# Optimization experiments

Measured on AMD Instinct MI355X. Metric: run time of the kernel, lower is better.

Reference implementation:

```python
import math
import jax, jax.numpy as jnp
from jax import lax

D_MODEL = 1024
BATCH = 8
SEQ = 8192
DEPTH = 1

GRID_W = 64
CTX_LEN = 256
MIX_WIDTH = D_MODEL
SSM_WIDTH = MIX_WIDTH // 2
SSM_GROUP = 16
SSM_GROUPS = SSM_WIDTH // SSM_GROUP
SSM_STATE = 64
ATTN_WIDTH = MIX_WIDTH - SSM_WIDTH
DIFF_HEADS = 4
DIFF_HEAD_DIM = ATTN_WIDTH // (2 * DIFF_HEADS)
ROT_FREQS = DIFF_HEAD_DIM // 4
ROPE_BASE = 10000.0
IN_WIDTH = SSM_WIDTH + 3 * ATTN_WIDTH
D_FF = 128 * ((8 * D_MODEL // 3 + 127) // 128)
Q_BLOCK = 128
N_MOD = 9
EPS = 1e-6


def rms_norm(x, g):
    xf = x.astype(jnp.float32)
    y = xf * lax.rsqrt(jnp.mean(xf * xf, axis=-1, keepdims=True) + EPS)
    return (y * g.astype(jnp.float32)).astype(x.dtype)


def adaln(h, g, mod, i):
    return rms_norm(h, g) * (1.0 + mod[:, :, 3 * i + 1]) + mod[:, :, 3 * i]


def swiglu(h, w_in, w_out):
    gate, up = jnp.split(h @ w_in, 2, axis=-1)
    return (jax.nn.silu(gate) * up) @ w_out


def axial_rope_tables(rows):
    row = jnp.repeat(jnp.arange(rows, dtype=jnp.float32), GRID_W)
    col = jnp.tile(jnp.arange(GRID_W, dtype=jnp.float32), rows)
    inv_freq = ROPE_BASE ** (-jnp.arange(ROT_FREQS, dtype=jnp.float32) / ROT_FREQS)
    ang = jnp.stack([row[:, None] * inv_freq, col[:, None] * inv_freq], axis=1)
    return jnp.cos(ang), jnp.sin(ang)


def apply_axial_rope(t, cos, sin):
    ts = t.astype(jnp.float32).reshape(*t.shape[:-1], 2, 2, ROT_FREQS)
    x1 = ts[..., 0, :]
    x2 = ts[..., 1, :]
    cb = cos[None, :, None, None]
    sb = sin[None, :, None, None]
    out = jnp.stack([x1 * cb - x2 * sb, x2 * cb + x1 * sb], axis=-2)
    return out.reshape(t.shape).astype(t.dtype)


def cmul(ar, ai, br, bi):
    return ar * br - ai * bi, ar * bi + ai * br


def zoh_discretise(a_re, a_im, log_dt, b_re, b_im):
    dt = jnp.exp(log_dt)[:, None]
    mag = jnp.exp(dt * a_re)
    abar_re = mag * jnp.cos(dt * a_im)
    abar_im = mag * jnp.sin(dt * a_im)
    zr = abar_re - 1.0
    zi = abar_im
    den = a_re * a_re + a_im * a_im
    coef_re = (zr * a_re + zi * a_im) / den
    coef_im = (zi * a_re - zr * a_im) / den
    bbar_re, bbar_im = cmul(coef_re[..., None], coef_im[..., None], b_re, b_im)
    return abar_re, abar_im, bbar_re, bbar_im


def diag_scan(abar_re, abar_im, bu_re, bu_im, reverse):
    length = bu_re.shape[1]
    a_re = jnp.broadcast_to(abar_re, (1, length) + abar_re.shape)
    a_im = jnp.broadcast_to(abar_im, (1, length) + abar_im.shape)

    def combine(e1, e2):
        a1r, a1i, b1r, b1i = e1
        a2r, a2i, b2r, b2i = e2
        ar, ai = cmul(a2r, a2i, a1r, a1i)
        br, bi = cmul(a2r, a2i, b1r, b1i)
        return ar, ai, br + b2r, bi + b2i

    return lax.associative_scan(combine, (a_re, a_im, bu_re, bu_im), axis=1, reverse=reverse)


def s5_readout(h_re, h_im, c_re, c_im):
    return jnp.einsum('blgp,ghp->blgh', h_re, c_re) - jnp.einsum('blgp,ghp->blgh', h_im, c_im)


def s5_bidirectional(u_lat, u_ctx, a_re, a_im, log_dt, b_re, b_im, c_re, c_im, d_skip,
                     w_glu, b_glu, with_ctx_out):
    f32 = jnp.float32
    out_dtype = u_lat.dtype
    u_lat = u_lat.astype(f32)
    u_ctx = u_ctx.astype(f32)
    d_skip = d_skip.astype(f32)
    y_lat = d_skip * u_lat
    y_ctx = d_skip * u_ctx if with_ctx_out else None
    for direction in range(2):
        reverse = direction == 1
        abr, abi, bbr, bbi = zoh_discretise(a_re[direction].astype(f32), a_im[direction].astype(f32),
                                            log_dt[direction].astype(f32),
                                            b_re[direction].astype(f32), b_im[direction].astype(f32))
        cr = c_re[direction].astype(f32)
        ci = c_im[direction].astype(f32)
        buc_r = jnp.einsum('blgh,gph->blgp', u_ctx, bbr)
        buc_i = jnp.einsum('blgh,gph->blgp', u_ctx, bbi)
        _, _, hc_r, hc_i = diag_scan(abr, abi, buc_r, buc_i, reverse)
        end = 0 if reverse else -1
        h0_r = hc_r[:, end][:, None]
        h0_i = hc_i[:, end][:, None]
        bul_r = jnp.einsum('blgh,gph->blgp', u_lat, bbr)
        bul_i = jnp.einsum('blgh,gph->blgp', u_lat, bbi)
        ap_r, ap_i, hl_r, hl_i = diag_scan(abr, abi, bul_r, bul_i, reverse)
        carry_r, carry_i = cmul(ap_r, ap_i, h0_r, h0_i)
        y_lat = y_lat + s5_readout(hl_r + carry_r, hl_i + carry_i, cr, ci)
        if with_ctx_out:
            y_ctx = y_ctx + s5_readout(hc_r, hc_i, cr, ci)

    def glu(y):
        g = jax.nn.gelu(y).reshape(*y.shape[:2], SSM_WIDTH)
        return g * jax.nn.sigmoid(g @ w_glu.astype(f32) + b_glu.astype(f32))

    out_ctx = glu(y_ctx).astype(out_dtype) if with_ctx_out else None
    return glu(y_lat).astype(out_dtype), out_ctx


def diff_softmax_attend(q, k, v, lam):
    s = jnp.einsum('bqhcd,bkhcd->bhcqk', q, k).astype(jnp.float32) * (DIFF_HEAD_DIM ** -0.5)
    p = jax.nn.softmax(s, axis=-1)
    p_diff = p[:, :, 0] - lam * p[:, :, 1]
    return jnp.einsum('bhqk,bkhe->bqhe', p_diff.astype(v.dtype), v)


def differential_attention(q_lat, k_lat, v_lat, q_ctx, k_ctx, v_ctx, lam_q, lam_k, subln_g,
                           lam_init, with_ctx_out):
    f32 = jnp.float32
    lam = (jnp.exp(jnp.sum(lam_q[0].astype(f32) * lam_k[0].astype(f32)))
           - jnp.exp(jnp.sum(lam_q[1].astype(f32) * lam_k[1].astype(f32))) + lam_init)
    B, L = q_lat.shape[:2]
    k_all = jnp.concatenate([k_lat, k_ctx], axis=1)
    v_all = jnp.concatenate([v_lat, v_ctx], axis=1)
    nb = L // Q_BLOCK
    q_blocks = q_lat.reshape(B, nb, Q_BLOCK, DIFF_HEADS, 2, DIFF_HEAD_DIM).swapaxes(0, 1)
    o = lax.map(lambda qb: diff_softmax_attend(qb, k_all, v_all, lam), q_blocks)
    o_lat = o.swapaxes(0, 1).reshape(B, L, DIFF_HEADS, 2 * DIFF_HEAD_DIM)

    def finish(out):
        return (rms_norm(out, subln_g) * (1.0 - lam_init)).reshape(*out.shape[:2], ATTN_WIDTH)

    out_ctx = finish(diff_softmax_attend(q_ctx, k_ctx, v_ctx, lam)) if with_ctx_out else None
    return finish(o_lat), out_ctx


def split_mixer_inputs(p):
    b, n, _ = p.shape
    o1 = SSM_WIDTH
    o2 = o1 + ATTN_WIDTH
    o3 = o2 + ATTN_WIDTH
    u = p[..., :o1].reshape(b, n, SSM_GROUPS, SSM_GROUP)
    q = p[..., o1:o2].reshape(b, n, DIFF_HEADS, 2, DIFF_HEAD_DIM)
    k = p[..., o2:o3].reshape(b, n, DIFF_HEADS, 2, DIFF_HEAD_DIM)
    v = p[..., o3:].reshape(b, n, DIFF_HEADS, 2 * DIFF_HEAD_DIM)
    return u, q, k, v


def hybrid_mixer(h_lat, h_ctx, cos, sin, w_in, w_out, a_re, a_im, log_dt, b_re, b_im, c_re, c_im,
                 d_skip, w_glu, b_glu, lam_q, lam_k, subln_g, lam_init, with_ctx_out):
    u_lat, q_lat, k_lat, v_lat = split_mixer_inputs(h_lat @ w_in)
    u_ctx, q_ctx, k_ctx, v_ctx = split_mixer_inputs(h_ctx @ w_in)
    q_lat = apply_axial_rope(q_lat, cos, sin)
    k_lat = apply_axial_rope(k_lat, cos, sin)
    s_lat, s_ctx = s5_bidirectional(u_lat, u_ctx, a_re, a_im, log_dt, b_re, b_im, c_re, c_im,
                                    d_skip, w_glu, b_glu, with_ctx_out)
    a_lat, a_ctx = differential_attention(q_lat, k_lat, v_lat, q_ctx, k_ctx, v_ctx, lam_q, lam_k,
                                          subln_g, lam_init, with_ctx_out)
    y_lat = jnp.concatenate([s_lat, a_lat], axis=-1) @ w_out
    y_ctx = jnp.concatenate([s_ctx, a_ctx], axis=-1) @ w_out if with_ctx_out else None
    return y_lat, y_ctx


def setup_inputs(seed: int = 0) -> dict:
    key = jax.random.key(seed)
    ks = jax.random.split(key, 26)
    f32 = jnp.float32
    nrm = lambda k, shape, s: jax.random.normal(k, shape, f32) * s
    D, G, P, H = D_MODEL, SSM_GROUPS, SSM_STATE, SSM_GROUP
    a_im0 = math.pi * jnp.arange(P, dtype=f32)
    log_lo, log_hi = math.log(0.001), math.log(0.1)
    return {
        'x': nrm(ks[0], (BATCH, SEQ, D), 1.0),
        'c': nrm(ks[1], (BATCH, D), 1.0),
        'ctx': nrm(ks[2], (BATCH, CTX_LEN, D), 1.0),
        'c_ctx': nrm(ks[3], (D,), 1.0),
        'w_mod': nrm(ks[4], (DEPTH, D, N_MOD * D), 0.5 * D ** -0.5),
        'b_mod': nrm(ks[5], (DEPTH, N_MOD * D), 0.02),
        'norm_g': 1.0 + nrm(ks[6], (DEPTH, 3, D), 0.02),
        'ffn_w_in': nrm(ks[7], (DEPTH, 2, D, 2 * D_FF), D ** -0.5),
        'ffn_w_out': nrm(ks[8], (DEPTH, 2, D_FF, D), D_FF ** -0.5),
        'w_in': nrm(ks[9], (DEPTH, D, IN_WIDTH), D ** -0.5),
        'w_out': nrm(ks[10], (DEPTH, MIX_WIDTH, D), MIX_WIDTH ** -0.5),
        'ssm_a_re': -0.5 + nrm(ks[11], (DEPTH, 2, G, P), 0.01),
        'ssm_a_im': a_im0 + nrm(ks[12], (DEPTH, 2, G, P), 0.01),
        'ssm_log_dt': log_lo + (log_hi - log_lo) * jax.random.uniform(ks[13], (DEPTH, 2, G), f32),
        'ssm_b_re': nrm(ks[14], (DEPTH, 2, G, P, H), (2 * H) ** -0.5),
        'ssm_b_im': nrm(ks[15], (DEPTH, 2, G, P, H), (2 * H) ** -0.5),
        'ssm_c_re': nrm(ks[16], (DEPTH, 2, G, H, P), (2 * P) ** -0.5),
        'ssm_c_im': nrm(ks[17], (DEPTH, 2, G, H, P), (2 * P) ** -0.5),
        'ssm_d': nrm(ks[18], (DEPTH, G, H), 1.0),
        'w_glu': nrm(ks[19], (DEPTH, SSM_WIDTH, SSM_WIDTH), SSM_WIDTH ** -0.5),
        'b_glu': nrm(ks[20], (DEPTH, SSM_WIDTH), 0.02),
        'lam_q': nrm(ks[21], (DEPTH, 2, DIFF_HEAD_DIM), 0.1),
        'lam_k': nrm(ks[22], (DEPTH, 2, DIFF_HEAD_DIM), 0.1),
        'subln_g': 1.0 + nrm(ks[23], (DEPTH, 2 * DIFF_HEAD_DIM), 0.02),
        'final_g': 1.0 + nrm(ks[24], (D,), 0.02),
    }


def reference(x, c, ctx, c_ctx, w_mod, b_mod, norm_g, ffn_w_in, ffn_w_out, w_in, w_out,
              ssm_a_re, ssm_a_im, ssm_log_dt, ssm_b_re, ssm_b_im, ssm_c_re, ssm_c_im, ssm_d,
              w_glu, b_glu, lam_q, lam_k, subln_g, final_g):
    B, L, _ = x.shape
    rows = L // GRID_W
    cos, sin = axial_rope_tables(rows)
    silu_c = jax.nn.silu(c)
    silu_cc = jax.nn.silu(c_ctx)
    for l in range(DEPTH):
        update_ctx = l < DEPTH - 1
        lam_init = 0.8 - 0.6 * math.exp(-0.3 * l)
        mod_lat = (silu_c @ w_mod[l] + b_mod[l]).reshape(B, 1, N_MOD, D_MODEL)
        mod_ctx = (silu_cc @ w_mod[l] + b_mod[l]).reshape(1, 1, N_MOD, D_MODEL)
        x = x + 0.5 * mod_lat[:, :, 2] * swiglu(adaln(x, norm_g[l, 0], mod_lat, 0),
                                                ffn_w_in[l, 0], ffn_w_out[l, 0])
        ctx = ctx + 0.5 * mod_ctx[:, :, 2] * swiglu(adaln(ctx, norm_g[l, 0], mod_ctx, 0),
                                                    ffn_w_in[l, 0], ffn_w_out[l, 0])
        y_lat, y_ctx = hybrid_mixer(adaln(x, norm_g[l, 1], mod_lat, 1),
                                    adaln(ctx, norm_g[l, 1], mod_ctx, 1),
                                    cos, sin, w_in[l], w_out[l], ssm_a_re[l], ssm_a_im[l],
                                    ssm_log_dt[l], ssm_b_re[l], ssm_b_im[l], ssm_c_re[l],
                                    ssm_c_im[l], ssm_d[l], w_glu[l], b_glu[l], lam_q[l], lam_k[l],
                                    subln_g[l], lam_init, update_ctx)
# ... rest of the reference not shown
```

## Files before the change

kernel.hip:

```cpp
#include <hip/hip_runtime.h>
#include <hip/hip_cooperative_groups.h>
#include <cstdio>
#include <cstdint>
namespace cg = cooperative_groups;
namespace pg8 {
#define PG8_LAS __attribute__((address_space(3)))
typedef unsigned short bf16_t;
typedef short bf16x8 __attribute__((ext_vector_type(8)));
typedef float f32x4 __attribute__((ext_vector_type(4)));
typedef unsigned u32x4 __attribute__((ext_vector_type(4)));
constexpr int BM = 256, BK = 64, HALF = 128, HTB = HALF * BK * 2  , STAGE_BYTES = 8 * HTB, NXCD = 8, WGM = 8;

__host__ __device__ __forceinline__ int lds_byte(int r, int c) { const int st = (r >> 4) * 2 + (c >> 5), rr = r & 15, cc = c & 31, ob = rr * 64 + cc * 2; return st * 1024 + (ob ^ (((ob >> 9) & 1) << 5)); }
__host__ __device__ __forceinline__ void stage_rc(int b, int& R, int& C) { const int st = b / 1024, sb = b % 1024, swz = sb ^ (((sb >> 9) & 1) << 5); R = (st >> 1) * 16 + swz / 64; C = (st & 1) * 32 + (swz % 64) / 2; }
__host__ __device__ __forceinline__ int perm32(int rho) { const int n = rho >> 4, i = rho & 15; return 8 * (i >> 2) + 4 * n + (i & 3); }

struct Unit { int pm, pn; };
struct Gemm { const bf16_t* A; const bf16_t* Bt; int M, N, K; };

__device__ __forceinline__ unsigned cvt_pk_bf16(float lo, float hi) { unsigned r; asm volatile("v_cvt_pk_bf16_f32 %0, %1, %2" : "=v"(r) : "v"(lo), "v"(hi)); return r; }
typedef float f32x2 __attribute__((ext_vector_type(2)));
typedef unsigned u32x2 __attribute__((ext_vector_type(2)));
constexpr int ROWS_B = 8448, TILES_B = 33, NROWS = 8 * ROWS_B;

// ... 513 lines not shown
    const double q = r * 0.125, q2 = q * q;
    double sp = -1.0 / 1307674368000.0; sp = sp * q2 + 1.0 / 6227020800.0; sp = sp * q2 - 1.0 / 39916800.0; sp = sp * q2 + 1.0 / 362880.0; sp = sp * q2 - 1.0 / 5040.0; sp = sp * q2 + 1.0 / 120.0; sp = sp * q2 - 1.0 / 6.0; sp = sp * q2 + 1.0;
    double cp = 1.0 / 20922789888000.0; cp = cp * q2 - 1.0 / 87178291200.0; cp = cp * q2 + 1.0 / 479001600.0; cp = cp * q2 - 1.0 / 3628800.0; cp = cp * q2 + 1.0 / 40320.0; cp = cp * q2 - 1.0 / 720.0; cp = cp * q2 + 1.0 / 24.0; cp = cp * q2 - 0.5; cp = cp * q2 + 1.0;
    double ss = sp * q, cc = cp;
#pragma unroll
    for (int i = 0; i < 3; ++i) { const double s2 = 2.0 * ss * cc, c2 = cc * cc - ss * ss; ss = s2; cc = c2; }
    s = ss; c = cc;
}

__device__ __forceinline__ void transpose_item(const float* W, int K, int N, bf16* WT, int mode, LAS float* scr, int item, int lane) {
    const int nblk = N / 32, kb = item / nblk, nb = item % nblk, k0 = 64 * kb, n0 = 32 * nb;
    { const float* wp = W + (size_t)(k0 + (lane >> 5)) * N + n0 + (lane & 31); float v[32];
#pragma unroll
      for (int i = 0; i < 32; ++i) v[i] = wp[(size_t)(2 * i) * N];
#pragma unroll
      for (int i = 0; i < 32; ++i) scr[(2 * i + (lane >> 5)) * 33 + (lane & 31)] = v[i]; }
    LDS_WAIT(); asm volatile("" ::: "memory");
    const int c = lane & 7;
#pragma unroll
    for (int j = 0; j < 4; ++j) { const int n = (lane >> 3) + 8 * j; const LAS float* s = scr + (8 * c) * 33 + n;
        const int src = n0 + n; int drow = src;
        if (mode == 1) { const int up = src >= DFF ? 1 : 0, ff = src - up * DFF; drow = (ff >> 7) * 256 + up * 128 + (ff & 127); }
        else if (mode == 2) { if (src >= 512 && src < 1536) drow = n0 + 2 * (n & 15) + (n >> 4); }
        v4u o; o.x = pk2(s[0 * 33], s[1 * 33]); o.y = pk2(s[2 * 33], s[3 * 33]); o.z = pk2(s[4 * 33], s[5 * 33]); o.w = pk2(s[6 * 33], s[7 * 33]);
        *(v4u*)(WT + (size_t)drow * K + k0 + 8 * c) = o; }
    LDS_WAIT(); asm volatile("" ::: "memory");
}

template <int MODE>
__device__ __forceinline__ void norm_rows16(const float* src, bf16* dstb, float* dstf, const float* g, const float* shift, const float* scale, int lane) {
    f32x4 gs[4], sh[4];
#pragma unroll
    for (int j = 0; j < 4; ++j) { const int cidx = 4 * lane + 256 * j; const f32x4 gv = *(const f32x4*)(g + cidx);
        if (MODE == 0) { const f32x4 sc = *(const f32x4*)(scale + cidx); gs[j] = gv * (sc + 1.0f); sh[j] = *(const f32x4*)(shift + cidx); } else { gs[j] = gv; sh[j] = (f32x4){0.f, 0.f, 0.f, 0.f}; } }
#pragma unroll 2
    for (int r = 0; r < 16; ++r) {
        const f32x4* xr = (const f32x4*)(src + (size_t)r * DM) + lane;
        f32x4 v[4]; float s = 0.f;
#pragma unroll
        for (int j = 0; j < 4; ++j) { v[j] = xr[64 * j]; s += (v[j].x * v[j].x + v[j].y * v[j].y) + (v[j].z * v[j].z + v[j].w * v[j].w); }
        const float rstd = 1.0f / sqrtf(wave_sum(s) * (1.0f / DM) + 1e-6f);
        if (MODE == 0) {
            unsigned long long* o8 = (unsigned long long*)(dstb + (size_t)r * DM) + lane;
#pragma unroll
            for (int j = 0; j < 4; ++j) { const f32x4 y = v[j] * rstd * gs[j] + sh[j]; o8[64 * j] = (unsigned long long)pk2(y.x, y.y) | ((unsigned long long)pk2(y.z, y.w) << 32); }
        } else {
            f32x4* of = (f32x4*)(dstf + (size_t)r * DM) + lane;
#pragma unroll
            for (int j = 0; j < 4; ++j) of[64 * j] = v[j] * rstd * gs[j];
        }
    }
}

__device__ __forceinline__ int crow16(int r, int hi) { return (r & 3) + 8 * (r >> 2) + 4 * hi; }
typedef float f32x2_t __attribute__((ext_vector_type(2))); typedef __bf16 bf16x2_t __attribute__((ext_vector_type(2)));
__device__ __forceinline__ unsigned cvtpk2(float lo, float hi) { f32x2_t v = {lo, hi}; bf16x2_t b = __builtin_convertvector(v, bf16x2_t); return __builtin_bit_cast(unsigned, b); }

template <bool FULL>
__device__ __forceinline__ void s5_unit(LAS unsigned char* lds, int b, int c, int gq, const bf16* U, const float2* ABAR, const bf16* BBT, const bf16* CM,
                                        const float2* HIN, float2* E, const float* dskip, bf16* G, float* YF) {
    int tid_ = threadIdx.x; asm volatile("" : "+v"(tid_));
    const int lane = tid_ & 63, wave = __builtin_amdgcn_readfirstlane(tid_ >> 6);
    const int g = gq * 8 + wave, hi = lane >> 5, r32 = lane & 31;
    LAS unsigned* scr = (LAS unsigned*)(lds + wave * 8704);
    const size_t r0 = (size_t)b * ROWS_B + (size_t)c * 256;
    const bf16* ubase = U + (r0 + r32) * 512 + g * 16 + hi * 8;
    const int ch = lane & 15; const float dv = dskip[g * 16 + ch];
    const size_t obase = (r0 + (lane >> 4) * 4) * 512 + g * 16 + ch;
    LAS unsigned short* yt_l = (LAS unsigned short*)(lds + 69632 + wave * 8192) + ((lane >> 4) * 4) * 16 + ch;
#pragma unroll
    for (int dir = 0; dir < 2; ++dir) {
        const int dg = dir * 32 + g;
        const float2 ab = ABAR[dg * 64 + lane];
        bf16x8 bb[4], cm[4];
#pragma unroll
        for (int blk = 0; blk < 4; ++blk) bb[blk] = *(const bf16x8*)(BBT + ((size_t)(dg * 4 + blk) * 32 + r32) * 16 + hi * 8);
        if (FULL) {
#pragma unroll
            for (int ks = 0; ks < 4; ++ks) cm[ks] = *(const bf16x8*)(CM + ((size_t)dg * 16 + (lane & 15)) * 128 + ks * 32 + (lane >> 4) * 8);
        }
        const size_t sidx = ((((size_t)b * 33 + c) * 32 + g) * 2 + dir) * 64 + lane;
        float hr = 0.f, hm = 0.f;
        if (FULL) { const float2 h0 = HIN[sidx]; hr = h0.x; hm = h0.y; }
#define S5_TB(q) (dir == 0 ? ((q) < 8 ? (q) * 32 : 224) : ((q) < 8 ? (7 - (q)) * 32 : 0))
#define S5_LDU(dst, q) do { _Pragma("unroll") for (int mt = 0; mt < 2; ++mt) _Pragma("unroll") for (int j = 0; j < 4; ++j) dst[mt][j] = U[obase + (size_t)(S5_TB(q) + mt * 16 + j) * 512]; } while (0)
        bf16x8 a_0 = *(const bf16x8*)(ubase + (size_t)S5_TB(0) * 512), a_1 = *(const bf16x8*)(ubase + (size_t)S5_TB(1) * 512), a_2 = *(const bf16x8*)(ubase + (size_t)S5_TB(2) * 512);
        unsigned short u_0[2][4], u_1[2][4], u_2[2][4];
        if (FULL && dir == 1) { S5_LDU(u_0, 0); S5_LDU(u_1, 1); S5_LDU(u_2, 2); }
#pragma unroll 1
        for (int sb = 0; sb < 8; ++sb) {
            const int tb = dir == 0 ? sb * 32 : (7 - sb) * 32;
            const bf16x8 a = a_0; a_0 = a_1; a_1 = a_2; a_2 = *(const bf16x8*)(ubase + (size_t)S5_TB(sb + 3) * 512);
            unsigned short uvv[2][4];
            if (FULL && dir == 1) {
#pragma unroll
                for (int mt = 0; mt < 2; ++mt)
#pragma unroll
                    for (int j = 0; j < 4; ++j) { uvv[mt][j] = u_0[mt][j]; u_0[mt][j] = u_1[mt][j]; u_1[mt][j] = u_2[mt][j]; }
                S5_LDU(u_2, sb + 3);
            }
            const f32x16 z = {};
#pragma unroll
            for (int hf = 0; hf < 2; ++hf) {
                const f32x16 c0 = __builtin_amdgcn_mfma_f32_32x32x16_bf16(a, bb[hf], z, 0, 0, 0), c2 = __builtin_amdgcn_mfma_f32_32x32x16_bf16(a, bb[2 + hf], z, 0, 0, 0);
#pragma unroll
                for (int r = 0; r < 16; ++r) { const int row = crow16(r, hi); scr[row * 68 + hf * 32 + r32] = cvtpk2(c0[r], c2[r]); }
            }
            LDS_WAIT(); asm volatile("" ::: "memory");
#pragma unroll
            for (int half = 0; half < 2; ++half) {
                unsigned v[16];
#pragma unroll
                for (int q = 0; q < 16; ++q) { const int t = dir == 0 ? half * 16 + q : 31 - (half * 16 + q); v[q] = scr[t * 68 + lane]; }
#pragma unroll
                for (int q = 0; q < 16; ++q) { const int t = dir == 0 ? half * 16 + q : 31 - (half * 16 + q);
                    const float re = __uint_as_float(v[q] << 16), im = __uint_as_float(v[q] & 0xffff0000u);
                    const float nr = fmaf(ab.x, hr, fmaf(-ab.y, hm, re)), ni = fmaf(ab.x, hm, fmaf(ab.y, hr, im)); hr = nr; hm = ni;
                    if (FULL) scr[t * 68 + lane] = cvtpk2(hr, hm); }
                asm volatile("" ::: "memory");
            }
            if (FULL) {
                LDS_WAIT(); asm volatile("" ::: "memory");
                f32x4 yt[2];
#pragma unroll
                for (int mt = 0; mt < 2; ++mt) { yt[mt] = (f32x4){0.f, 0.f, 0.f, 0.f};
#pragma unroll
                    for (int ks = 0; ks < 4; ++ks) { const bf16x8 hf8 = *(const LAS bf16x8*)((const LAS unsigned char*)scr + (mt * 16 + (lane & 15)) * 272 + ks * 64 + (lane >> 4) * 16);
                        yt[mt] = __builtin_amdgcn_mfma_f32_16x16x32_bf16(hf8, cm[ks], yt[mt], 0, 0, 0); } }
#pragma unroll
                for (int mt = 0; mt < 2; ++mt)
#pragma unroll
                    for (int j = 0; j < 4; ++j) { LAS unsigned short* yp = yt_l + (tb + mt * 16 + j) * 16;
                        if (dir == 0) *yp = (unsigned short)f2bf(yt[mt][j]);
                        else { const float uv = __uint_as_float((unsigned)uvv[mt][j] << 16); const float yv = __uint_as_float((unsigned)*yp << 16) + yt[mt][j] + dv * uv;
                            const float zz = 1.5957691216057308f * (yv + 0.044715f * yv * yv * yv); *yp = (unsigned short)f2bf(yv * pg8::fast_sigmoid(zz)); } }
                LDS_WAIT(); asm volatile("" ::: "memory");
            }
        }
        if (!FULL) E[sidx] = make_float2(hr, hm);
    }
    if (FULL) {
        LDS_WAIT(); asm volatile("" ::: "memory");
        const LAS unsigned char* yb = (const LAS unsigned char*)(lds + 69632 + wave * 8192);
#pragma unroll
        for (int it = 0; it < 8; ++it) { const int row = it * 32 + (lane >> 1), hf = lane & 1;
            const v4u w = *(const LAS v4u*)(yb + row * 32 + hf * 16);
            *(v4u*)(G + (r0 + row) * 512 + g * 16 + hf * 8) = w; }
        LDS_WAIT(); asm volatile("" ::: "memory");
    }
}

__device__ __forceinline__ void cmulf(float ar, float ai, float br, float bi, float& cr, float& ci) { cr = ar * br - ai * bi; ci = ar * bi + ai * br; }
__device__ __forceinline__ void s5_unit_a(int b, int c, int gq, const bf16* U, const float2* ABAR, const bf16* BBT, float2* E) {
    int tid_ = threadIdx.x; asm volatile("" : "+v"(tid_));
    const int lane = tid_ & 63, wave = __builtin_amdgcn_readfirstlane(tid_ >> 6);
    const int g = gq * 8 + wave, hi = lane >> 5, r32 = lane & 31;
    const size_t r0 = (size_t)b * ROWS_B + (size_t)c * 256;
    const bf16* ubase = U + (r0 + r32) * 512 + g * 16 + hi * 8;
#pragma unroll
    for (int dir = 0; dir < 2; ++dir) {
        const int dg = dir * 32 + g;
        bf16x8 bb[4];
#pragma unroll
        for (int blk = 0; blk < 4; ++blk) bb[blk] = *(const bf16x8*)(BBT + ((size_t)(dg * 4 + blk) * 32 + r32) * 16 + hi * 8);
        float wr[2][16], wi[2][16], a32r[2], a32i[2];
#pragma unroll
        for (int hf = 0; hf < 2; ++hf) {
            const float2 ab = ABAR[dg * 64 + hf * 32 + r32];
            float qr[4], qi[4], orr[4], oi[4];
            qr[0] = 1.f; qi[0] = 0.f; qr[1] = ab.x; qi[1] = ab.y; cmulf(qr[1], qi[1], ab.x, ab.y, qr[2], qi[2]); cmulf(qr[2], qi[2], ab.x, ab.y, qr[3], qi[3]);
            float a4r, a4i; cmulf(qr[2], qi[2], qr[2], qi[2], a4r, a4i);
            orr[0] = 1.f; oi[0] = 0.f; cmulf(a4r, a4i, a4r, a4i, orr[1], oi[1]); cmulf(orr[1], oi[1], orr[1], oi[1], orr[2], oi[2]); cmulf(orr[2], oi[2], orr[1], oi[1], orr[3], oi[3]);
            cmulf(orr[2], oi[2], orr[2], oi[2], a32r[hf], a32i[hf]);
            const bool use4 = dir == 0 ? (hi == 0) : (hi != 0);
            const float br = use4 ? a4r : 1.f, bi = use4 ? a4i : 0.f;
#pragma unroll
            for (int r = 0; r < 16; ++r) { const int jq = dir == 0 ? 3 - (r & 3) : (r & 3), jo = dir == 0 ? 3 - (r >> 2) : (r >> 2);
                float tr, ti; cmulf(qr[jq], qi[jq], orr[jo], oi[jo], tr, ti); cmulf(tr, ti, br, bi, wr[hf][r], wi[hf][r]); }
        }
        float hr[2] = {0.f, 0.f}, hm[2] = {0.f, 0.f};
        bf16x8 a_0 = *(const bf16x8*)(ubase + (size_t)(dir == 0 ? 0 : 224) * 512), a_1 = *(const bf16x8*)(ubase + (size_t)(dir == 0 ? 32 : 192) * 512);
#pragma unroll 1
        for (int sb = 0; sb < 8; ++sb) {
            const bf16x8 a = a_0; a_0 = a_1;
            { const int q = sb + 2 < 8 ? sb + 2 : 7; a_1 = *(const bf16x8*)(ubase + (size_t)(dir == 0 ? q * 32 : (7 - q) * 32) * 512); }
            const f32x16 z = {};
#pragma unroll
            for (int hf = 0; hf < 2; ++hf) {
                const f32x16 cre = __builtin_amdgcn_mfma_f32_32x32x16_bf16(a, bb[hf], z, 0, 0, 0), cim = __builtin_amdgcn_mfma_f32_32x32x16_bf16(a, bb[2 + hf], z, 0, 0, 0);
                float er = 0.f, ei = 0.f;
#pragma unroll
                for (int r = 0; r < 16; ++r) { er = fmaf(wr[hf][r], cre[r], fmaf(-wi[hf][r], cim[r], er)); ei = fmaf(wr[hf][r], cim[r], fmaf(wi[hf][r], cre[r], ei)); }
                er += __shfl_xor(er, 32); ei += __shfl_xor(ei, 32);
                const float nr = fmaf(a32r[hf], hr[hf], fmaf(-a32i[hf], hm[hf], er)), ni = fmaf(a32r[hf], hm[hf], fmaf(a32i[hf], hr[hf], ei));
                hr[hf] = nr; hm[hf] = ni;
            }
        }
        const size_t sidx = ((((size_t)b * 33 + c) * 32 + g) * 2 + dir) * 64 + lane;
        E[sidx] = hi ? make_float2(hr[1], hm[1]) : make_float2(hr[0], hm[0]);
    }
}

typedef GAS unsigned gu32;
#define RLX_AGENT __ATOMIC_RELAXED, __HIP_MEMORY_SCOPE_AGENT
#define XB_TMO      128
#define XB_XCNT(j)  (256  + 64 * (j))
#define XB_XSUB(j)  (1280 + 64 * (j))
#define XB_XGEN(j)  (2304 + 64 * (j))
#define XB_TOP      3328
#define XB_TOPGEN   3392
#define XCD_BAR_WORDS 3456
#define XB_SPIN_CAP (1u << 18)

__device__ __forceinline__ unsigned xb_ld(unsigned* p)              { return __hip_atomic_load(p, __ATOMIC_RELAXED, __HIP_MEMORY_SCOPE_AGENT); }
__device__ __forceinline__ unsigned xb_add(unsigned* p, unsigned v) { return __hip_atomic_fetch_add(p, v, __ATOMIC_RELAXED, __HIP_MEMORY_SCOPE_AGENT); }
__device__ __forceinline__ unsigned xb_xcc_id() { return (unsigned)__builtin_amdgcn_s_getreg((3 << 11) | 20) & 0xFu; }
#define XB_SPIN(cond, bar) do { unsigned _sp = 0; while (cond) { __builtin_amdgcn_s_sleep(1); \
    if ((++_sp & 255u) == 0u) { if (xb_ld(&(bar)[XB_TMO])) break; if (_sp > XB_SPIN_CAP) { atomicAdd(&(bar)[XB_TMO], 1u); break; } } } } while (0)

struct XcdBarrier {
    unsigned* bar; unsigned x;
    volatile LAS unsigned* st;
};

__device__ __forceinline__ XcdBarrier xcd_barrier_post(unsigned* bar, volatile LAS unsigned* st) {
    XcdBarrier b; b.bar = bar; b.x = xb_xcc_id(); b.st = st;
    if (threadIdx.x == 0) (void)xb_add(&bar[XB_XCNT(b.x)], 1u);
    return b;
}
__device__ __forceinline__ void xcd_barrier_complete(unsigned* bar, unsigned x, unsigned& nloc, unsigned& nx) {
    const unsigned G = gridDim.x * gridDim.y * gridDim.z;
    unsigned sum, cnt, mine, sp = 0u;
    for (;;) {
        sum = 0u; cnt = 0u; mine = 0u;
#pragma unroll
        for (unsigned j = 0; j < 16; ++j) { const unsigned c = xb_ld(&bar[XB_XCNT(j)]); sum += c; cnt += (c > 0u) ? 1u : 0u; mine = (j == x) ? c : mine; }
        if (sum == G) break;
        __builtin_amdgcn_s_sleep(1);
        if ((++sp & 255u) == 0u) { if (xb_ld(&bar[XB_TMO])) break; if (sp > XB_SPIN_CAP) { atomicAdd(&bar[XB_TMO], 1u); break; } }
    }
    nloc = mine > 0u ? mine : 1u; nx = cnt > 0u ? cnt : 1u;
}

__device__ __forceinline__ void xcd_barrier(const XcdBarrier& b) {
    asm volatile("s_waitcnt vmcnt(0)" ::: "memory");
    __syncthreads();
    if (threadIdx.x == 0) {
        unsigned* bar = b.bar;
        __builtin_amdgcn_s_waitcnt(0);
        unsigned nloc = b.st[0], nx = b.st[1];
        if (nloc == 0u) { xcd_barrier_complete(bar, b.x, nloc, nx); b.st[0] = nloc; b.st[1] = nx; }
        const unsigned old = xb_add(&bar[XB_XSUB(b.x)], 1u);
        const unsigned gen = old / nloc;
        if (old + 1u == (gen + 1u) * nloc) {
            __builtin_amdgcn_fence(__ATOMIC_RELEASE, "agent");
            asm volatile("s_waitcnt vmcnt(0)" ::: "memory");
            const unsigned og = xb_add(&bar[XB_TOP], 1u);
            const unsigned tg = og / nx;
            if (og + 1u == (tg + 1u) * nx) xb_add(&bar[XB_TOPGEN], 1u);
            else XB_SPIN(xb_ld(&bar[XB_TOPGEN]) == tg, bar);
            __builtin_amdgcn_fence(__ATOMIC_ACQUIRE, "agent");
            xb_add(&bar[XB_XGEN(b.x)], 1u);
            asm volatile("s_waitcnt vmcnt(0)" ::: "memory");
        } else {
            XB_SPIN(xb_ld(&bar[XB_XGEN(b.x)]) == gen, bar);
            __builtin_amdgcn_fence(__ATOMIC_ACQUIRE, "agent");
            asm volatile("s_waitcnt vmcnt(0)" ::: "memory");
        }
    }
    __syncthreads();
}

#ifndef PHMASK
#define PHMASK 0xFFFFF
#endif
#define PH(k) if ((PHMASK >> (k)) & 1)
struct Args { const float* in[25]; float* out; unsigned char* ws; };
__device__ __forceinline__ const float* karg(int i) {
    unsigned off = (unsigned)i * 8u; asm volatile("" : "+s"(off));
    return *(const float* const __attribute__((address_space(4)))*)((const char __attribute__((address_space(4)))*)__builtin_amdgcn_kernarg_segment_ptr() + off);
}

__global__ void __launch_bounds__(NTHR, 2) hymba_fwd(Args a) {
    extern __shared__ __attribute__((aligned(16))) unsigned char lds[];
    cg::grid_group grid = cg::this_grid();
    const int tid = threadIdx.x, lane = tid & 63, wave = __builtin_amdgcn_readfirstlane(tid >> 6);
    const int G = gridDim.x, bx = blockIdx.x;
    const int vcu = (G % 8 == 0) ? (bx % 8) * (G / 8) + bx / 8 : bx;
    const int gw = vcu * NWAVES + wave, NGW = G * NWAVES;
    LAS unsigned char* ldsl = (LAS unsigned char*)lds;
#define KIN(i) karg(i)
#define ws_p ((unsigned char*)karg(26))
#define out_p ((float*)karg(25))
#define x_in KIN(0)
#define cvec KIN(1)
#define ctx KIN(2)
#define c_ctx KIN(3)
#define w_mod KIN(4)
#define b_mod KIN(5)
#define norm_g KIN(6)
#define ffn_w_in KIN(7)
#define ffn_w_out KIN(8)
#define w_in KIN(9)
#define w_out KIN(10)
#define ssm_a_re KIN(11)
#define ssm_a_im KIN(12)
#define ssm_log_dt KIN(13)
#define ssm_b_re KIN(14)
#define ssm_b_im KIN(15)
#define ssm_c_re KIN(16)
#define ssm_c_im KIN(17)
#define ssm_d KIN(18)
#define w_glu KIN(19)
#define b_glu KIN(20)
#define lam_q KIN(21)
#define lam_k KIN(22)
#define subln_g KIN(23)
#define final_g KIN(24)
#define MISC ((float*)(ws_p + WS_CTL))
#define MOD ((float*)(ws_p + WS_MOD))
#define ABAR ((float2*)(ws_p + WS_ABAR))
#define APOW ((float2*)(ws_p + WS_APOW))
#define BBT ((bf16*)(ws_p + WS_BBT))
#define CM ((bf16*)(ws_p + WS_CM))
#define ROPE ((float*)(ws_p + WS_ROPE))
#define W1A ((bf16*)(ws_p + WS_W1A))
#define W1B ((bf16*)(ws_p + WS_W1B))
#define W2A ((bf16*)(ws_p + WS_W2A))
#define W2B ((bf16*)(ws_p + WS_W2B))
#define WIN ((bf16*)(ws_p + WS_WIN))
#define WOUT ((bf16*)(ws_p + WS_WOUT))
#define WGLU ((bf16*)(ws_p + WS_WGLU))
#define EST ((float2*)(ws_p + WS_E))
#define HIN ((float2*)(ws_p + WS_HIN))
#define XC ((float*)(ws_p + WS_XC))
#define XN ((bf16*)(ws_p + WS_XN))
#define SA ((bf16*)(ws_p + WS_XN))
#define ACT ((bf16*)(ws_p + WS_ACT))
#define OATT ((float*)(ws_p + WS_OATT))
#define GB ((bf16*)(ws_p + WS_G))
#define YFB ((float*)(ws_p + WS_OATT + 132 * MiB))
#define BIAS1 ((float*)(ws_p + WS_BIAS1))
#define BIAS2 ((float*)(ws_p + WS_BIAS2))
#define RSS1 ((float*)(ws_p + WS_RSS1))
#define RSS2 ((float*)(ws_p + WS_RSS2))
#define XN2 ((bf16*)(ws_p + WS_U))
#define UB ((bf16*)(ws_p + WS_U))
#define QB ((bf16*)(ws_p + WS_Q))
#define KB ((bf16*)(ws_p + WS_K))
#define VB ((bf16*)(ws_p + WS_V))
    (void)a;
    { volatile LAS unsigned* st0 = (volatile LAS unsigned*)(ldsl + 138240); if (tid < 4) st0[tid] = 0u; }
    __syncthreads();
    XcdBarrier xbar = xcd_barrier_post((unsigned*)(ws_p + WS_BAR), (volatile LAS unsigned*)(ldsl + 138240));
#define GSYNC() xcd_barrier(xbar)

    PH(0) {
        if (bx < 288) {
            LAS float* sl = (LAS float*)ldsl; LAS float* part = (LAS float*)(ldsl + 36864);
            for (int i = tid; i < 9 * DM; i += NTHR) { const float v = i < 8 * DM ? cvec[i] : c_ctx[i - 8 * DM]; sl[i] = v / (1.0f + __expf(-v)); }
            __syncthreads();
            for (int unit = bx; unit < 288; unit += G) {
                const int cl = tid & 31, kg = tid >> 5, k0 = kg * 64; const float* wp = w_mod + (size_t)k0 * NMODV + unit * 32 + cl;
                float acc[9];
#pragma unroll
                for (int i = 0; i < 9; ++i) acc[i] = 0.f;
#pragma unroll 4
                for (int kk = 0; kk < 64; kk += 4) {
                    const float w0 = wp[(size_t)(kk + 0) * NMODV], w1 = wp[(size_t)(kk + 1) * NMODV], w2 = wp[(size_t)(kk + 2) * NMODV], w3 = wp[(size_t)(kk + 3) * NMODV];
#pragma unroll
                    for (int i = 0; i < 9; ++i) { const f32x4 sv = *(const LAS f32x4*)(sl + i * DM + k0 + kk); acc[i] = fmaf(sv.x, w0, fmaf(sv.y, w1, fmaf(sv.z, w2, fmaf(sv.w, w3, acc[i])))); }
                }
#pragma unroll
                for (int i = 0; i < 9; ++i) part[(kg * 9 + i) * 32 + cl] = acc[i];
                __syncthreads();
                if (tid < 288) { const int i = tid >> 5; float sum = 0.f;
#pragma unroll
                    for (int k = 0; k < 16; ++k) sum += part[(k * 9 + i) * 32 + cl];
                    MOD[i * NMODV + unit * 32 + cl] = sum + b_mod[unit * 32 + cl]; }
                __syncthreads();
            }
        }
        __syncthreads();
        {
            LAS float* scr = (LAS float*)(ldsl + wave * 16384);
            constexpr int I_1A = (DM / 64) * (2 * DFF / 32), I_1B = (DFF / 64) * (DM / 32), I_IN = (DM / 64) * (2048 / 32), I_OUT = (DM / 64) * (DM / 32), I_GLU = (512 / 64) * (512 / 32);
            constexpr int NITEMS = 2 * I_1A + 2 * I_1B + I_IN + I_OUT + I_GLU;
            for (int it = gw; it < NITEMS; it += NGW) {
                int r = it;
                if (r < I_1A) { transpose_item(ffn_w_in, DM, 2 * DFF, W1A, 1, scr, r, lane); continue; } r -= I_1A;
                if (r < I_1A) { transpose_item(ffn_w_in + (size_t)DM * 2 * DFF, DM, 2 * DFF, W2A, 1, scr, r, lane); continue; } r -= I_1A;
                if (r < I_1B) { transpose_item(ffn_w_out, DFF, DM, W1B, 0, scr, r, lane); continue; } r -= I_1B;
                if (r < I_1B) { transpose_item(ffn_w_out + (size_t)DFF * DM, DFF, DM, W2B, 0, scr, r, lane); continue; } r -= I_1B;
                if (r < I_IN) { transpose_item(w_in, DM, 2048, WIN, 2, scr, r, lane); continue; } r -= I_IN;
                if (r < I_OUT) { transpose_item(w_out, DM, DM, WOUT, 0, scr, r, lane); continue; } r -= I_OUT;
                transpose_item(w_glu, 512, 512, WGLU, 0, scr, r, lane);
            }
        }
        const int gt = bx * NTHR + tid, NT_ALL = G * NTHR;
        for (int i = gt; i < 2 * 32 * 64; i += NT_ALL) {
            const int p = i & 63, dg = i >> 6;
            const double dt = dexp((double)ssm_log_dt[dg]), are = (double)ssm_a_re[i], aim = (double)ssm_a_im[i];
            double s1, c1, s2, c2; dsincos(dt * aim, s1, c1); dsincos(256.0 * dt * aim, s2, c2);
            const double mag = dexp(dt * are), mag2 = dexp(256.0 * dt * are);
            const double abr = mag * c1, abi = mag * s1;
            ABAR[i] = make_float2((float)abr, (float)abi); APOW[i] = make_float2((float)(mag2 * c2), (float)(mag2 * s2));
            const double zr = abr - 1.0, zi = abi, den = are * are + aim * aim;
            const double cr = (zr * are + zi * aim) / den, ci = (zi * are - zr * aim) / den;
            const float* bre = ssm_b_re + (size_t)i * 16; const float* bim = ssm_b_im + (size_t)i * 16;
            bf16* dre = BBT + ((size_t)(dg * 4 + (p >> 5)) * 32 + (p & 31)) * 16; bf16* dim = BBT + ((size_t)(dg * 4 + 2 + (p >> 5)) * 32 + (p & 31)) * 16;
#pragma unroll
            for (int h = 0; h < 16; ++h) { const double br = (double)bre[h], bi = (double)bim[h]; dre[h] = (bf16)f2bf((float)(cr * br - ci * bi)); dim[h] = (bf16)f2bf((float)(cr * bi + ci * br)); }
        }
        for (int i = gt; i < 2 * 32 * 16 * 64; i += NT_ALL) {
            const int p = i & 63, dgh = i >> 6;
            ((unsigned*)CM)[(size_t)dgh * 64 + p] = pk2(ssm_c_re[i], -ssm_c_im[i]);
        }
        for (int i = gt; i < 128 * 16; i += NT_ALL) {
            const int f = i & 15, pos = i >> 4;
            const double inv = dexp(-(double)f * (9.210340371976182736 / 16.0)); double s, c; dsincos((double)pos * inv, s, c);
            ROPE[2 * i] = (float)c; ROPE[2 * i + 1] = (float)s;
        }
        for (int i = gt; i < NROWS; i += NT_ALL) { RSS1[i] = 0.f; RSS2[i] = 0.f; }
        if (gt == 0) { float s0 = 0.f, s1 = 0.f; for (int d = 0; d < 64; ++d) { s0 += lam_q[d] * lam_k[d]; s1 += lam_q[64 + d] * lam_k[64 + d]; } MISC[0] = expf(s0) - expf(s1) + 0.2f; }
    }
    grid.sync();

#define NORM_PASS(SRC_LAT, SRC_CTX, NIDX, LATONLY) do { int tid_l = threadIdx.x; asm volatile("" : "+v"(tid_l)); const int lane_l = tid_l & 63, gw_l = vcu * NWAVES + __builtin_amdgcn_readfirstlane(tid_l >> 6); \
        for (int it = gw_l; it < NROWS / 16; it += NGW) { const int r0 = it * 16, pm = r0 >> 8, b = pm / TILES_B, jt = pm - b * TILES_B, rl = r0 & 255; \
            if ((LATONLY) && jt == 32) continue; \
            const float* src = jt < 32 ? (SRC_LAT) + ((size_t)b * SEQ + jt * 256 + rl) * DM : (SRC_CTX) + ((size_t)b * CTXL + rl) * DM; \
            const float* mv = MOD + (jt < 32 ? b : 8) * NMODV + 3 * (NIDX) * DM; \
            norm_rows16<0>(src, XN + (size_t)r0 * DM, nullptr, norm_g + (NIDX) * DM, mv, mv + DM, lane_l); } } while (0)

    PH(1) {
        if (bx < 240) {
            const bool isin = bx < 64; const int unit = isin ? bx : bx - 64, N = isin ? 2048 : 2 * DFF, soff = isin ? 3 * DM : 6 * DM;
            const float* W = isin ? w_in : ffn_w_in + (size_t)DM * 2 * DFF; float* BO = isin ? BIAS1 : BIAS2;
            LAS float* sl = (LAS float*)ldsl; LAS float* part = (LAS float*)(ldsl + 36864);
            for (int i = tid; i < 9 * DM; i += NTHR) sl[i] = MOD[(i >> 10) * NMODV + soff + (i & 1023)];
            __syncthreads();
            const int cl = tid & 31, kg = tid >> 5, k0 = kg * 64; const float* wp = W + (size_t)k0 * N + unit * 32 + cl;
            float acc[9];
#pragma unroll
            for (int i = 0; i < 9; ++i) acc[i] = 0.f;
#pragma unroll 4
            for (int kk = 0; kk < 64; kk += 4) {
                const float w0 = wp[(size_t)(kk + 0) * N], w1 = wp[(size_t)(kk + 1) * N], w2 = wp[(size_t)(kk + 2) * N], w3 = wp[(size_t)(kk + 3) * N];
#pragma unroll
                for (int i = 0; i < 9; ++i) { const f32x4 sv = *(const LAS f32x4*)(sl + i * DM + k0 + kk); acc[i] = fmaf(sv.x, w0, fmaf(sv.y, w1, fmaf(sv.z, w2, fmaf(sv.w, w3, acc[i])))); }
            }
#pragma unroll
            for (int i = 0; i < 9; ++i) part[(kg * 9 + i) * 32 + cl] = acc[i];
            __syncthreads();
            if (tid < 288) { const int i = tid >> 5; float sum = 0.f;
#pragma unroll
                for (int k = 0; k < 16; ++k) sum += part[(k * 9 + i) * 32 + cl];
                const int src = unit * 32 + cl; int drow = src;
                if (isin) { if (src >= 512 && src < 1536) drow = unit * 32 + 2 * (cl & 15) + (cl >> 4); }
                else { const int up = src >= DFF ? 1 : 0, ff = src - up * DFF; drow = (ff >> 7) * 256 + up * 128 + (ff & 127); }
                BO[i * N + drow] = sum; }
            __syncthreads();
        }
        NORM_PASS(x_in, ctx, 0, false);
    }
    GSYNC();
    PH(2) { pg8::Gemm g{XN, W1A, NROWS, 2 * DFF, DM}; pg8::TileOrder S; S.init(264, 22, G, bx, 0); pg8::EpiSwiglu E{ACT, DFF, nullptr, nullptr};
      pg8::gemm_phase<pg8::EpiSwiglu, pg8::TileOrder, true, true>(ldsl, g, S, E); }
    GSYNC();
    PH(3) { pg8::Gemm g{ACT, W1B, NROWS, DM, DFF}; pg8::TileOrder S; S.init(264, 4, G, bx, 0); pg8::EpiResidNorm E{x_in, ctx, out_p, XC, MOD, 2 * DM, 1, norm_g + DM, 4 * DM, XN, RSS1};
      pg8::gemm_phase<pg8::EpiResidNorm, pg8::TileOrder, true, true>(ldsl, g, S, E); }
    GSYNC();
    PH(5) { pg8::Gemm g{XN, WIN, NROWS, 2048, DM}; pg8::TileOrder S; S.init(264, 8, G, bx, 0); pg8::EpiInproj E{UB, QB, KB, VB, ROPE, RSS1, BIAS1};
      pg8::gemm_phase<pg8::EpiInproj, pg8::TileOrder, true, true>(ldsl, g, S, E); }
    GSYNC();
    PH(6) for (int un = vcu; un < 8 * 33 * 4; un += G) { const int gq = un & 3, bc = un >> 2, b = bc / 33, c = bc - b * 33;
        s5_unit_a(b, c, gq, UB, ABAR, BBT, EST); }
    GSYNC();
    PH(7) if (bx < 64) {
        const int i = bx * NTHR + tid;
        const int p = i & 63, dir = (i >> 6) & 1, g = (i >> 7) & 31, b = i >> 12;
        const float2 ap = APOW[(dir * 32 + g) * 64 + p];
#define SIDX(cc) (((((size_t)b * 33 + (cc)) * 32 + g) * 2 + dir) * 64 + p)
        float2 h = EST[SIDX(32)];
        if (dir == 0) { HIN[SIDX(0)] = h; for (int c = 0; c < 31; ++c) { const float2 e = EST[SIDX(c)]; const float nr = fmaf(ap.x, h.x, fmaf(-ap.y, h.y, e.x)), ni = fmaf(ap.x, h.y, fmaf(ap.y, h.x, e.y)); h = make_float2(nr, ni); HIN[SIDX(c + 1)] = h; } }
        else { HIN[SIDX(31)] = h; for (int c = 31; c > 0; --c) { const float2 e = EST[SIDX(c)]; const float nr = fmaf(ap.x, h.x, fmaf(-ap.y, h.y, e.x)), ni = fmaf(ap.x, h.y, fmaf(ap.y, h.x, e.y)); h = make_float2(nr, ni); HIN[SIDX(c - 1)] = h; } }
#undef SIDX
    }
    PH(8) {
        const float lam = MISC[0];
        for (int un = vcu; un < 8 * 4 * 32; un += G) {
            const int qb = un & 31, bh = un >> 5, b = bh >> 2, h = bh & 3;
            const size_t rb = (size_t)b * ROWS_B, rq = rb + (size_t)qb * 256;
            attn::body<0>(QB + rq * 512 + h * 128, KB + rb * 512 + h * 128, VB + rb * 512 + h * 128, OATT + rq * 512 + h * 128, nullptr, lam, subln_g, ROWS_B, (char*)lds);
            attn::body<1>(QB + rq * 512 + h * 128 + 64, KB + rb * 512 + h * 128 + 64, VB + rb * 512 + h * 128, OATT + rq * 512 + h * 128, SA + rq * 1024 + 512 + h * 128, lam, subln_g, ROWS_B, (char*)lds);
        }
    }
    GSYNC();
    PH(9) for (int un = vcu; un < 8 * 32 * 4; un += G) { const int gq = un & 3, bc = un >> 2, b = bc >> 5, c = bc & 31;
        s5_unit<true>(ldsl, b, c, gq, UB, ABAR, BBT, CM, HIN, EST, ssm_d, GB, YFB); }
    GSYNC();
    PH(10) { pg8::Gemm g{GB, WGLU, NROWS, 512, 512}; pg8::TileOrder S; S.init(256, 2, G, bx, 1); pg8::EpiGlu E{GB, b_glu, SA};
      pg8::gemm_phase<pg8::EpiGlu, pg8::TileOrder, true, true>(ldsl, g, S, E); }
    GSYNC();
    PH(12) { pg8::Gemm g{SA, WOUT, NROWS, DM, DM}; pg8::TileOrder S; S.init(256, 4, G, bx, 1); pg8::EpiResidNorm E{out_p, XC, out_p, XC, MOD, 5 * DM, 0, norm_g + 2 * DM, 7 * DM, XN2, RSS2};
      pg8::gemm_phase<pg8::EpiResidNorm, pg8::TileOrder, true, true>(ldsl, g, S, E); }
    GSYNC();
    PH(14) { pg8::Gemm g{XN2, W2A, NROWS, 2 * DFF, DM}; pg8::TileOrder S; S.init(256, 22, G, bx, 1); pg8::EpiSwiglu E{ACT, DFF, RSS2, BIAS2};
      pg8::gemm_phase<pg8::EpiSwiglu, pg8::TileOrder, true, true>(ldsl, g, S, E); }
    GSYNC();
    PH(15) { pg8::Gemm g{ACT, W2B, NROWS, DM, DFF}; pg8::TileOrder S; S.init(256, 4, G, bx, 1); pg8::EpiResid E{out_p, XC, out_p, XC, MOD, 8 * DM, 0.5f};
      pg8::gemm_phase<pg8::EpiResid, pg8::TileOrder, true, true>(ldsl, g, S, E); }
    GSYNC();
    PH(16) { int tid_l = threadIdx.x; asm volatile("" : "+v"(tid_l)); const int lane_l = tid_l & 63, gw_l = vcu * NWAVES + __builtin_amdgcn_readfirstlane(tid_l >> 6);
        for (int it = gw_l; it < NB * SEQ / 16; it += NGW) norm_rows16<1>(out_p + (size_t)it * 16 * DM, nullptr, out_p + (size_t)it * 16 * DM, final_g, nullptr, nullptr, lane_l); }
#undef NORM_PASS
}

extern "C" void kernel_launch(void* const* d_in, const int* in_sizes, int n_in, void* d_out, int out_size, void* d_ws, size_t ws_size, hipStream_t stream) {
    static int grid = 0;
    if (grid == 0) {
        if (n_in != 25 || in_sizes[0] != NB * SEQ * DM || out_size != NB * SEQ * DM || ws_size < WS_END) {
            fprintf(stderr, "kernel_launch: shape mismatch (n_in %d, in0 %d, out %d, ws %zu, need %zu); nothing launched\n", n_in, n_in > 0 ? in_sizes[0] : -1, out_size, ws_size, (size_t)WS_END); grid = -1; return; }
        int dev = 0, cus = 0, per_cu = 0;
        if (hipGetDevice(&dev) != hipSuccess || hipDeviceGetAttribute(&cus, hipDeviceAttributeMultiprocessorCount, dev) != hipSuccess) { grid = -1; return; }
        if (hipFuncSetAttribute((const void*)hymba_fwd, hipFuncAttributeMaxDynamicSharedMemorySize, LDS_BYTES) != hipSuccess) { fprintf(stderr, "kernel_launch: hipFuncSetAttribute failed\n"); grid = -1; return; }
        if (hipOccupancyMaxActiveBlocksPerMultiprocessor(&per_cu, (const void*)hymba_fwd, NTHR, LDS_BYTES) != hipSuccess || per_cu < 1) { fprintf(stderr, "kernel_launch: occupancy query says %d\n", per_cu); per_cu = 1; }
        (void)hipGetLastError();
        grid = cus * (per_cu > 1 ? 1 : per_cu);
        if (grid != 256) fprintf(stderr, "kernel_launch: grid %d (expected 256)\n", grid);
    }
    if (grid < 0) return;
    (void)hipMemsetAsync((char*)d_ws + WS_BAR, 0, BAR_ZERO_BYTES, stream);
    Args a{};
    for (int i = 0; i < 25; ++i) a.in[i] = (const float*)d_in[i];
    a.out = (float*)d_out; a.ws = (unsigned char*)d_ws;
    void* args[] = {&a};
    const hipError_t e = hipLaunchCooperativeKernel((const void*)hymba_fwd, dim3(grid), dim3(NTHR), args, LDS_BYTES, stream);
    if (e != hipSuccess) fprintf(stderr, "kernel_launch: cooperative launch failed: %s (grid %d)\n", hipGetErrorString(e), grid);
}
```

Measured before the change: 5.674 ms.

## Defer weight transposes into FFN phase, stage S5 inputs in LDS, hoist weight loads

Transposes of the second FFN weights, output projection and GLU weights move out of the setup phase. They now run in phase 3 on blocks with index 32 and up, after their GEMM tiles, so they overlap with the first FFN's down-projection. The S5 chunk-state pass first stages its U tile into LDS with coalesced loads and reads MFMA operands from there. The full S5 pass drops its three-deep register prefetch in favour of a single-step prefetch with direct loads. The modulation matvecs preload all 64 weight values into registers before the FMA loop, which raises register pressure.

```diff
diff --git a/kernel.hip b/kernel.hip
--- a/kernel.hip
+++ b/kernel.hip
@@ -619,22 +619,18 @@
         const size_t sidx = ((((size_t)b * 33 + c) * 32 + g) * 2 + dir) * 64 + lane;
         float hr = 0.f, hm = 0.f;
         if (FULL) { const float2 h0 = HIN[sidx]; hr = h0.x; hm = h0.y; }
-#define S5_TB(q) (dir == 0 ? ((q) < 8 ? (q) * 32 : 224) : ((q) < 8 ? (7 - (q)) * 32 : 0))
-#define S5_LDU(dst, q) do { _Pragma("unroll") for (int mt = 0; mt < 2; ++mt) _Pragma("unroll") for (int j = 0; j < 4; ++j) dst[mt][j] = U[obase + (size_t)(S5_TB(q) + mt * 16 + j) * 512]; } while (0)
-        bf16x8 a_0 = *(const bf16x8*)(ubase + (size_t)S5_TB(0) * 512), a_1 = *(const bf16x8*)(ubase + (size_t)S5_TB(1) * 512), a_2 = *(const bf16x8*)(ubase + (size_t)S5_TB(2) * 512);
-        unsigned short u_0[2][4], u_1[2][4], u_2[2][4];
-        if (FULL && dir == 1) { S5_LDU(u_0, 0); S5_LDU(u_1, 1); S5_LDU(u_2, 2); }
+        bf16x8 a_nx = *(const bf16x8*)(ubase + (size_t)(dir == 0 ? 0 : 224) * 512);
 #pragma unroll 1
         for (int sb = 0; sb < 8; ++sb) {
             const int tb = dir == 0 ? sb * 32 : (7 - sb) * 32;
-            const bf16x8 a = a_0; a_0 = a_1; a_1 = a_2; a_2 = *(const bf16x8*)(ubase + (size_t)S5_TB(sb + 3) * 512);
+            const bf16x8 a = a_nx;
+            { const int tn = dir == 0 ? (sb < 7 ? tb + 32 : tb) : (sb < 7 ? tb - 32 : tb); a_nx = *(const bf16x8*)(ubase + (size_t)tn * 512); }
             unsigned short uvv[2][4];
             if (FULL && dir == 1) {
 #pragma unroll
                 for (int mt = 0; mt < 2; ++mt)
 #pragma unroll
-                    for (int j = 0; j < 4; ++j) { uvv[mt][j] = u_0[mt][j]; u_0[mt][j] = u_1[mt][j]; u_1[mt][j] = u_2[mt][j]; }
-                S5_LDU(u_2, sb + 3);
+                    for (int j = 0; j < 4; ++j) { const size_t idx = obase + (size_t)(tb + mt * 16 + j) * 512; uvv[mt][j] = U[idx]; }
             }
             const f32x16 z = {};
 #pragma unroll
@@ -688,12 +684,19 @@
 }
 
 __device__ __forceinline__ void cmulf(float ar, float ai, float br, float bi, float& cr, float& ci) { cr = ar * br - ai * bi; ci = ar * bi + ai * br; }
-__device__ __forceinline__ void s5_unit_a(int b, int c, int gq, const bf16* U, const float2* ABAR, const bf16* BBT, float2* E) {
+__device__ __forceinline__ void s5_unit_a(LAS unsigned char* lds, int b, int c, int gq, const bf16* U, const float2* ABAR, const bf16* BBT, float2* E) {
     int tid_ = threadIdx.x; asm volatile("" : "+v"(tid_));
     const int lane = tid_ & 63, wave = __builtin_amdgcn_readfirstlane(tid_ >> 6);
     const int g = gq * 8 + wave, hi = lane >> 5, r32 = lane & 31;
     const size_t r0 = (size_t)b * ROWS_B + (size_t)c * 256;
-    const bf16* ubase = U + (r0 + r32) * 512 + g * 16 + hi * 8;
+    LAS unsigned char* ut = lds + wave * 8192;
+    { v4u t8[8];
+#pragma unroll
+      for (int it = 0; it < 8; ++it) t8[it] = *(const v4u*)(U + (r0 + it * 32 + (lane >> 1)) * 512 + g * 16 + (lane & 1) * 8);
+#pragma unroll
+      for (int it = 0; it < 8; ++it) *(LAS v4u*)(ut + (it * 32 + (lane >> 1)) * 32 + (lane & 1) * 16) = t8[it]; }
+    LDS_WAIT(); asm volatile("" ::: "memory");
+    const LAS unsigned char* ua = ut + r32 * 32 + hi * 16;
 #pragma unroll
     for (int dir = 0; dir < 2; ++dir) {
         const int dg = dir * 32 + g;
@@ -716,11 +719,9 @@
                 float tr, ti; cmulf(qr[jq], qi[jq], orr[jo], oi[jo], tr, ti); cmulf(tr, ti, br, bi, wr[hf][r], wi[hf][r]); }
         }
         float hr[2] = {0.f, 0.f}, hm[2] = {0.f, 0.f};
-        bf16x8 a_0 = *(const bf16x8*)(ubase + (size_t)(dir == 0 ? 0 : 224) * 512), a_1 = *(const bf16x8*)(ubase + (size_t)(dir == 0 ? 32 : 192) * 512);
 #pragma unroll 1
         for (int sb = 0; sb < 8; ++sb) {
-            const bf16x8 a = a_0; a_0 = a_1;
-            { const int q = sb + 2 < 8 ? sb + 2 : 7; a_1 = *(const bf16x8*)(ubase + (size_t)(dir == 0 ? q * 32 : (7 - q) * 32) * 512); }
+            const bf16x8 a = *(const LAS bf16x8*)(ua + (dir == 0 ? sb * 32 : (7 - sb) * 32) * 32);
             const f32x16 z = {};
 #pragma unroll
             for (int hf = 0; hf < 2; ++hf) {
@@ -736,6 +737,7 @@
         const size_t sidx = ((((size_t)b * 33 + c) * 32 + g) * 2 + dir) * 64 + lane;
         E[sidx] = hi ? make_float2(hr[1], hm[1]) : make_float2(hr[0], hm[0]);
     }
+    LDS_WAIT(); asm volatile("" ::: "memory");
 }
 
 typedef GAS unsigned gu32;
@@ -902,11 +904,13 @@
                 float acc[9];
 #pragma unroll
                 for (int i = 0; i < 9; ++i) acc[i] = 0.f;
-#pragma unroll 4
+                float wv[64];
+#pragma unroll
+                for (int kk = 0; kk < 64; ++kk) wv[kk] = wp[(size_t)kk * NMODV];
+#pragma unroll
                 for (int kk = 0; kk < 64; kk += 4) {
-                    const float w0 = wp[(size_t)(kk + 0) * NMODV], w1 = wp[(size_t)(kk + 1) * NMODV], w2 = wp[(size_t)(kk + 2) * NMODV], w3 = wp[(size_t)(kk + 3) * NMODV];
-#pragma unroll
-                    for (int i = 0; i < 9; ++i) { const f32x4 sv = *(const LAS f32x4*)(sl + i * DM + k0 + kk); acc[i] = fmaf(sv.x, w0, fmaf(sv.y, w1, fmaf(sv.z, w2, fmaf(sv.w, w3, acc[i])))); }
+#pragma unroll
+                    for (int i = 0; i < 9; ++i) { const f32x4 sv = *(const LAS f32x4*)(sl + i * DM + k0 + kk); acc[i] = fmaf(sv.x, wv[kk], fmaf(sv.y, wv[kk + 1], fmaf(sv.z, wv[kk + 2], fmaf(sv.w, wv[kk + 3], acc[i])))); }
                 }
 #pragma unroll
                 for (int i = 0; i < 9; ++i) part[(kg * 9 + i) * 32 + cl] = acc[i];
@@ -921,17 +925,13 @@
         __syncthreads();
         {
             LAS float* scr = (LAS float*)(ldsl + wave * 16384);
-            constexpr int I_1A = (DM / 64) * (2 * DFF / 32), I_1B = (DFF / 64) * (DM / 32), I_IN = (DM / 64) * (2048 / 32), I_OUT = (DM / 64) * (DM / 32), I_GLU = (512 / 64) * (512 / 32);
-            constexpr int NITEMS = 2 * I_1A + 2 * I_1B + I_IN + I_OUT + I_GLU;
+            constexpr int I_1A = (DM / 64) * (2 * DFF / 32), I_1B = (DFF / 64) * (DM / 32), I_IN = (DM / 64) * (2048 / 32);
+            constexpr int NITEMS = I_1A + I_1B + I_IN;
             for (int it = gw; it < NITEMS; it += NGW) {
                 int r = it;
                 if (r < I_1A) { transpose_item(ffn_w_in, DM, 2 * DFF, W1A, 1, scr, r, lane); continue; } r -= I_1A;
-                if (r < I_1A) { transpose_item(ffn_w_in + (size_t)DM * 2 * DFF, DM, 2 * DFF, W2A, 1, scr, r, lane); continue; } r -= I_1A;
                 if (r < I_1B) { transpose_item(ffn_w_out, DFF, DM, W1B, 0, scr, r, lane); continue; } r -= I_1B;
-                if (r < I_1B) { transpose_item(ffn_w_out + (size_t)DFF * DM, DFF, DM, W2B, 0, scr, r, lane); continue; } r -= I_1B;
-                if (r < I_IN) { transpose_item(w_in, DM, 2048, WIN, 2, scr, r, lane); continue; } r -= I_IN;
-                if (r < I_OUT) { transpose_item(w_out, DM, DM, WOUT, 0, scr, r, lane); continue; } r -= I_OUT;
-                transpose_item(w_glu, 512, 512, WGLU, 0, scr, r, lane);
+                transpose_item(w_in, DM, 2048, WIN, 2, scr, r, lane);
             }
         }
         const int gt = bx * NTHR + tid, NT_ALL = G * NTHR;
@@ -981,11 +981,13 @@
             float acc[9];
 #pragma unroll
             for (int i = 0; i < 9; ++i) acc[i] = 0.f;
-#pragma unroll 4
+            float wv[64];
+#pragma unroll
+            for (int kk = 0; kk < 64; ++kk) wv[kk] = wp[(size_t)kk * N];
+#pragma unroll
             for (int kk = 0; kk < 64; kk += 4) {
-                const float w0 = wp[(size_t)(kk + 0) * N], w1 = wp[(size_t)(kk + 1) * N], w2 = wp[(size_t)(kk + 2) * N], w3 = wp[(size_t)(kk + 3) * N];
-#pragma unroll
-                for (int i = 0; i < 9; ++i) { const f32x4 sv = *(const LAS f32x4*)(sl + i * DM + k0 + kk); acc[i] = fmaf(sv.x, w0, fmaf(sv.y, w1, fmaf(sv.z, w2, fmaf(sv.w, w3, acc[i])))); }
+#pragma unroll
+                for (int i = 0; i < 9; ++i) { const f32x4 sv = *(const LAS f32x4*)(sl + i * DM + k0 + kk); acc[i] = fmaf(sv.x, wv[kk], fmaf(sv.y, wv[kk + 1], fmaf(sv.z, wv[kk + 2], fmaf(sv.w, wv[kk + 3], acc[i])))); }
             }
 #pragma unroll
             for (int i = 0; i < 9; ++i) part[(kg * 9 + i) * 32 + cl] = acc[i];
@@ -1006,13 +1008,25 @@
       pg8::gemm_phase<pg8::EpiSwiglu, pg8::TileOrder, true, true>(ldsl, g, S, E); }
     GSYNC();
     PH(3) { pg8::Gemm g{ACT, W1B, NROWS, DM, DFF}; pg8::TileOrder S; S.init(264, 4, G, bx, 0); pg8::EpiResidNorm E{x_in, ctx, out_p, XC, MOD, 2 * DM, 1, norm_g + DM, 4 * DM, XN, RSS1};
-      pg8::gemm_phase<pg8::EpiResidNorm, pg8::TileOrder, true, true>(ldsl, g, S, E); }
+      pg8::gemm_phase<pg8::EpiResidNorm, pg8::TileOrder, true, true>(ldsl, g, S, E);
+      if (bx >= 32) {
+          int tid_l = threadIdx.x; asm volatile("" : "+v"(tid_l)); const int lane_l = tid_l & 63, wave_l = __builtin_amdgcn_readfirstlane(tid_l >> 6);
+          LAS float* scr = (LAS float*)(ldsl + wave_l * 16384);
+          constexpr int I_1A = (DM / 64) * (2 * DFF / 32), I_1B = (DFF / 64) * (DM / 32), I_OUT = (DM / 64) * (DM / 32), I_GLU = (512 / 64) * (512 / 32);
+          for (int it = (bx - 32) * NWAVES + wave_l; it < I_1A + I_1B + I_OUT + I_GLU; it += (G - 32) * NWAVES) {
+              int r = it;
+              if (r < I_1A) { transpose_item(ffn_w_in + (size_t)DM * 2 * DFF, DM, 2 * DFF, W2A, 1, scr, r, lane_l); continue; } r -= I_1A;
+              if (r < I_1B) { transpose_item(ffn_w_out + (size_t)DFF * DM, DFF, DM, W2B, 0, scr, r, lane_l); continue; } r -= I_1B;
+              if (r < I_OUT) { transpose_item(w_out, DM, DM, WOUT, 0, scr, r, lane_l); continue; } r -= I_OUT;
+              transpose_item(w_glu, 512, 512, WGLU, 0, scr, r, lane_l);
+          }
+      } }
     GSYNC();
     PH(5) { pg8::Gemm g{XN, WIN, NROWS, 2048, DM}; pg8::TileOrder S; S.init(264, 8, G, bx, 0); pg8::EpiInproj E{UB, QB, KB, VB, ROPE, RSS1, BIAS1};
       pg8::gemm_phase<pg8::EpiInproj, pg8::TileOrder, true, true>(ldsl, g, S, E); }
     GSYNC();
     PH(6) for (int un = vcu; un < 8 * 33 * 4; un += G) { const int gq = un & 3, bc = un >> 2, b = bc / 33, c = bc - b * 33;
-        s5_unit_a(b, c, gq, UB, ABAR, BBT, EST); }
+        s5_unit_a(ldsl, b, c, gq, UB, ABAR, BBT, EST); }
     GSYNC();
     PH(7) if (bx < 64) {
         const int i = bx * NTHR + tid;
```

Result: no change. 5.650 ms (-0.4%).
